# Optimization experiments

Measured on AMD Instinct MI355X. Metric: run time of the kernel, lower is better.

Reference implementation:

```python
"""Hybrid bidirectional encoder layer stack (parallel gated branches), applied to two request groups with shared weights.

Each layer: adaLN-modulated RMSNorm -> ONE combined input projection whose columns are partitioned into
  branch A (windowed GQA, +-128 tokens, per-head sink logit, ALiBi): q, k, v, SiLU gate path
  branch B (multi-head latent attention, DeepSeek-V3 style, decoupled rotary key): q latent, kv latent, rotary key, SiLU gate path
  merge gates: one per-channel sigmoid gate (D_MODEL wide) per branch.
Each branch output * silu(gate path) is projected to D_MODEL, the two are merged by the sigmoid gates,
then one output projection; residual add scaled by the adaLN gate. One final RMSNorm.

Inputs:  x_prompt (BATCH, SEQ, D_MODEL), x_sample (DEC_BATCH, DEC_SEQ, D_MODEL),
         c_prompt (BATCH, D_MODEL), c_sample (DEC_BATCH, D_MODEL), weights stacked over DEPTH.
Outputs: (y_prompt (BATCH, SEQ, D_MODEL), y_sample (DEC_BATCH, DEC_SEQ, D_MODEL)).
"""
import jax
import jax.numpy as jnp
from jax import lax

D_MODEL = 1024
BATCH = 4
SEQ = 4096
DEPTH = 1
DEC_BATCH = 2
DEC_SEQ = 16384

HEAD_DIM = 64
A_HEADS = D_MODEL // 128
A_KV_HEADS = 2
A_GROUP = A_HEADS // A_KV_HEADS
A_WIDTH = A_HEADS * HEAD_DIM
A_KV_WIDTH = A_KV_HEADS * HEAD_DIM
WINDOW = 128
BLOCK = 128
B_HEADS = D_MODEL // 128
Q_LORA = 3 * D_MODEL // 8
KV_LORA = D_MODEL // 4
NOPE_DIM = 64
ROPE_DIM = 32
V_DIM = 64
B_WIDTH = B_HEADS * V_DIM
ROPE_THETA = 10000.0
EPS = 1e-6

IN_WIDTHS = (A_WIDTH, A_KV_WIDTH, A_KV_WIDTH, A_WIDTH, Q_LORA, KV_LORA, ROPE_DIM, B_WIDTH, 2 * D_MODEL)
IN_SPLITS = tuple(sum(IN_WIDTHS[: i + 1]) for i in range(len(IN_WIDTHS) - 1))
D_IN = sum(IN_WIDTHS)


def rms_norm(x, gain):
    x32 = x.astype(jnp.float32)
    y = x32 * lax.rsqrt(jnp.mean(x32 * x32, axis=-1, keepdims=True) + EPS)
    return (y * gain.astype(jnp.float32)).astype(x.dtype)


def alibi_slopes(n):
    start = 2.0 ** (-8.0 / n)
    return start ** jnp.arange(1, n + 1, dtype=jnp.float32)


def rope_tables(S, dtype):
    inv = 1.0 / (ROPE_THETA ** (jnp.arange(0, ROPE_DIM, 2, dtype=jnp.float32) / ROPE_DIM))
    ang = jnp.arange(S, dtype=jnp.float32)[:, None] * inv[None, :]
    return jnp.cos(ang).astype(dtype), jnp.sin(ang).astype(dtype)


def apply_rope(x, cos, sin):
    x1, x2 = jnp.split(x, 2, axis=-1)
    return jnp.concatenate([x1 * cos - x2 * sin, x1 * sin + x2 * cos], axis=-1)


def windowed_gqa(q, k, v, sink):
    """Bidirectional banded GQA: |t - s| <= WINDOW, ALiBi penalty, per-head sink logit.
    q (B,S,A_WIDTH), k/v (B,S,A_KV_WIDTH), sink (A_HEADS,) -> (B,S,A_WIDTH)."""
    B, S, _ = q.shape
    nb = S // BLOCK
    q = q.reshape(B, nb, BLOCK, A_KV_HEADS, A_GROUP, HEAD_DIM) * (HEAD_DIM ** -0.5)
    pad = ((0, 0), (BLOCK, BLOCK), (0, 0), (0, 0))
    kp = jnp.pad(k.reshape(B, S, A_KV_HEADS, HEAD_DIM), pad).reshape(B, nb + 2, BLOCK, A_KV_HEADS, HEAD_DIM)
    vp = jnp.pad(v.reshape(B, S, A_KV_HEADS, HEAD_DIM), pad).reshape(B, nb + 2, BLOCK, A_KV_HEADS, HEAD_DIM)
    kb = jnp.concatenate([kp[:, :-2], kp[:, 1:-1], kp[:, 2:]], axis=2)
    vb = jnp.concatenate([vp[:, :-2], vp[:, 1:-1], vp[:, 2:]], axis=2)
    s = jnp.einsum("bnqhgd,bnkhd->bnhgqk", q, kb).astype(jnp.float32)
    qi = jnp.arange(BLOCK)
    kj = jnp.arange(3 * BLOCK)
    rel = kj[None, :] - BLOCK - qi[:, None]
    kpos = jnp.arange(nb)[:, None] * BLOCK - BLOCK + kj[None, :]
    valid = (jnp.abs(rel) <= WINDOW)[None] & ((kpos >= 0) & (kpos < S))[:, None, :]
    dist = jnp.abs(rel).astype(jnp.float32)
    bias = (-alibi_slopes(A_HEADS)[:, None, None] * dist[None]).reshape(A_KV_HEADS, A_GROUP, BLOCK, 3 * BLOCK)
    s = jnp.where(valid[None, :, None, None], s + bias[None, None], -1e30)
    sink_l = sink.astype(jnp.float32).reshape(A_KV_HEADS, A_GROUP)[None, None, :, :, None, None]
    m = jnp.maximum(jnp.max(s, axis=-1, keepdims=True), sink_l)
    p = jnp.exp(s - m)
    denom = jnp.sum(p, axis=-1, keepdims=True) + jnp.exp(sink_l - m)
    p = (p / denom).astype(vb.dtype)
    o = jnp.einsum("bnhgqk,bnkhd->bnqhgd", p, vb)
    return o.reshape(B, S, A_WIDTH)


def mla(cq, ckv, kr, g_q, w_uq, g_kv, w_ukv):
    """Multi-head latent attention, bidirectional, swept over 128-query blocks.
    cq (B,S,Q_LORA), ckv (B,S,KV_LORA), kr (B,S,ROPE_DIM) -> (B,S,B_WIDTH)."""
    B, S, _ = cq.shape
    nb = S // BLOCK
    q = (rms_norm(cq, g_q) @ w_uq).reshape(B, S, B_HEADS, NOPE_DIM + ROPE_DIM)
    q_nope, q_rope = q[..., :NOPE_DIM], q[..., NOPE_DIM:]
    kv = (rms_norm(ckv, g_kv) @ w_ukv).reshape(B, S, B_HEADS, NOPE_DIM + V_DIM)
    k_nope, v = kv[..., :NOPE_DIM], kv[..., NOPE_DIM:]
    cos, sin = rope_tables(S, cq.dtype)
    q_rope = apply_rope(q_rope, cos[:, None, :], sin[:, None, :])
    k_rope = apply_rope(kr, cos, sin)
    scale = (NOPE_DIM + ROPE_DIM) ** -0.5
    q = jnp.concatenate([q_nope, q_rope], axis=-1) * scale
    k = jnp.concatenate([k_nope, jnp.broadcast_to(k_rope[:, :, None, :], (B, S, B_HEADS, ROPE_DIM))], axis=-1)
    qb = q.reshape(B, nb, BLOCK, B_HEADS, NOPE_DIM + ROPE_DIM).transpose(1, 0, 2, 3, 4)

    def attend(q_blk):
        s = jnp.einsum("bqhd,bkhd->bhqk", q_blk, k).astype(jnp.float32)
        p = jax.nn.softmax(s, axis=-1).astype(v.dtype)
        return jnp.einsum("bhqk,bkhd->bqhd", p, v)

    o = lax.map(attend, qb)
    return o.transpose(1, 0, 2, 3, 4).reshape(B, S, B_WIDTH)


def encoder_layer(x, c, w_ada, b_ada, g_norm, w_in, g_q, w_uq, g_kv, w_ukv, sink, w_oa, w_ob, w_out):
    mod = jax.nn.silu(c) @ w_ada + b_ada
    shift, scale, gate_res = jnp.split(mod, 3, axis=-1)
    h = rms_norm(x, g_norm) * (1.0 + scale[:, None, :]) + shift[:, None, :]
    proj = h @ w_in
    qa, ka, va, za, cq, ckv, kr, zb, gm = jnp.split(proj, IN_SPLITS, axis=-1)
    ya = windowed_gqa(qa, ka, va, sink) * jax.nn.silu(za)
    yb = mla(cq, ckv, kr, g_q, w_uq, g_kv, w_ukv) * jax.nn.silu(zb)
    ga, gb = jnp.split(jax.nn.sigmoid(gm), 2, axis=-1)
    merged = ga * (ya @ w_oa) + gb * (yb @ w_ob)
    return x + gate_res[:, None, :] * (merged @ w_out)


def setup_inputs(seed: int = 0) -> dict:
    key = jax.random.key(seed)
    ks = jax.random.split(key, 20)
    f32 = jnp.float32
    nrm = lambda k, shape, s: jax.random.normal(k, shape, f32) * s
    return {
        "x_prompt": nrm(ks[0], (BATCH, SEQ, D_MODEL), 1.0),
        "x_sample": nrm(ks[1], (DEC_BATCH, DEC_SEQ, D_MODEL), 1.0),
        "c_prompt": nrm(ks[2], (BATCH, D_MODEL), 1.0),
        "c_sample": nrm(ks[3], (DEC_BATCH, D_MODEL), 1.0),
        "w_ada": nrm(ks[4], (DEPTH, D_MODEL, 3 * D_MODEL), 0.5 * D_MODEL ** -0.5),
        "b_ada": nrm(ks[5], (DEPTH, 3 * D_MODEL), 0.01),
        "g_norm": 1.0 + nrm(ks[6], (DEPTH, D_MODEL), 0.01),
        "w_in": nrm(ks[7], (DEPTH, D_MODEL, D_IN), D_MODEL ** -0.5),
        "g_q": 1.0 + nrm(ks[8], (DEPTH, Q_LORA), 0.01),
        "w_uq": nrm(ks[9], (DEPTH, Q_LORA, B_HEADS * (NOPE_DIM + ROPE_DIM)), Q_LORA ** -0.5),
        "g_kv": 1.0 + nrm(ks[10], (DEPTH, KV_LORA), 0.01),
        "w_ukv": nrm(ks[11], (DEPTH, KV_LORA, B_HEADS * (NOPE_DIM + V_DIM)), KV_LORA ** -0.5),
        "sink": nrm(ks[12], (DEPTH, A_HEADS), 0.5),
        "w_oa": nrm(ks[13], (DEPTH, A_WIDTH, D_MODEL), A_WIDTH ** -0.5),
        "w_ob": nrm(ks[14], (DEPTH, B_WIDTH, D_MODEL), B_WIDTH ** -0.5),
        "w_out": nrm(ks[15], (DEPTH, D_MODEL, D_MODEL), D_MODEL ** -0.5),
        "g_final": 1.0 + nrm(ks[16], (D_MODEL,), 0.01),
    }


def reference(x_prompt, x_sample, c_prompt, c_sample, w_ada, b_ada, g_norm, w_in, g_q, w_uq, g_kv, w_ukv,
              sink, w_oa, w_ob, w_out, g_final):
    def trunk(x, c):
        for l in range(DEPTH):
            x = encoder_layer(x, c, w_ada[l], b_ada[l], g_norm[l], w_in[l], g_q[l], w_uq[l], g_kv[l], w_ukv[l],
                              sink[l], w_oa[l], w_ob[l], w_out[l])
        return rms_norm(x, g_final)

    y_prompt = trunk(x_prompt, c_prompt)
    y_sample = trunk(x_sample, c_sample)
    return (y_prompt, y_sample)
```

## Files before the change

kernel.hip:

```cpp
#include <hip/hip_runtime.h>
#include <hip/hip_cooperative_groups.h>
#include <cstdio>
#include <cstdint>
namespace cg = cooperative_groups;

#ifndef MK_N_LAUNCHES
#define MK_N_LAUNCHES 1
#endif

constexpr int DM = 1024;
constexpr int NB_P = 4, S_P = 4096, NB_S = 2, S_S = 16384;
constexpr int M_P = NB_P * S_P, M_S = NB_S * S_S, M = M_P + M_S;
constexpr int D_IN = 4512, N_IN = 4608;
constexpr int NBATCH = NB_P + NB_S;
constexpr float EPS = 1e-6f;
constexpr float LOG2E = 1.4426950408889634f;
constexpr float QA_SCALE = 0.125f * LOG2E;
constexpr float QB_SCALE = 0.10206207261596575f * LOG2E;

constexpr size_t MiB = 1u << 20;
constexpr size_t WS_MOD = 0;
constexpr size_t MOD_BYTES = (size_t)NBATCH * 3 * DM * 4;
constexpr size_t WS_KMAX = WS_MOD + MOD_BYTES;
constexpr size_t ZERO_BYTES = MOD_BYTES + 256;
// ... 285 lines not shown
    const int keyn = (r32 >> 1) & 7, keyr = (r32 >> 2) & 3;
#pragma unroll
    for (int d0 = 0; d0 < 4; ++d0) { const int off = r32 * 128 + (((2 * d0 + hi) ^ keyn) << 4);
        const bf16x8 b0 = *reinterpret_cast<const bf16x8*>(Kn_s + off), b1 = *reinterpret_cast<const bf16x8*>(Kn_s + off + 32 * 128);
        p0 = __builtin_amdgcn_mfma_f32_32x32x16_bf16(b0, qr[d0], p0, 0, 0, 0);
        p1 = __builtin_amdgcn_mfma_f32_32x32x16_bf16(b1, qr[d0], p1, 0, 0, 0); }
    if constexpr (DQK == 96) {
#pragma unroll
        for (int d0 = 0; d0 < 2; ++d0) { const int off = r32 * 64 + (((2 * d0 + hi) ^ keyr) << 4);
            const bf16x8 b0 = *reinterpret_cast<const bf16x8*>(Kr_s + off), b1 = *reinterpret_cast<const bf16x8*>(Kr_s + off + 32 * 64);
            p0 = __builtin_amdgcn_mfma_f32_32x32x16_bf16(b0, qr[4 + d0], p0, 0, 0, 0);
            p1 = __builtin_amdgcn_mfma_f32_32x32x16_bf16(b1, qr[4 + d0], p1, 0, 0, 0); }
    }
}
template <bool WIN> __device__ __forceinline__ void partialSM(f32x16& p0, f32x16& p1, float& m_reg, float& alpha, int drel, float slope2, int hi) {
    if constexpr (WIN) {
#pragma unroll
        for (int r = 0; r < 16; ++r) { const int d0_ = drel + crow(r, hi), d1_ = d0_ + 32; const float a0 = fabsf((float)d0_), a1 = fabsf((float)d1_);
            p0[r] = (a0 <= 128.f) ? p0[r] - slope2 * a0 : -1e30f; p1[r] = (a1 <= 128.f) ? p1[r] - slope2 * a1 : -1e30f; }
    }
    float pmax = p0[0];
#pragma unroll
    for (int r = 1; r < 16; ++r) pmax = fmaxf(pmax, p0[r]);
#pragma unroll
    for (int r = 0; r < 16; ++r) pmax = fmaxf(pmax, p1[r]);
    { auto rr = __builtin_amdgcn_permlane32_swap(__float_as_uint(pmax), __float_as_uint(pmax), false, false); pmax = fmaxf(__uint_as_float(rr[0]), __uint_as_float(rr[1])); }
    float mn;
    if (__builtin_expect(__all(pmax - m_reg <= THR2), 1)) { mn = m_reg; alpha = 1.f; }
    else { mn = fmaxf(m_reg, pmax); alpha = __builtin_amdgcn_exp2f(m_reg - mn); m_reg = mn; }
#pragma unroll
    for (int r = 0; r < 16; ++r) { p0[r] = p0[r] - mn; p1[r] = p1[r] - mn; }
#pragma unroll
    for (int r = 0; r < 16; ++r) p0[r] = __builtin_amdgcn_exp2f(p0[r]);
}
__device__ __forceinline__ void finishSM(f32x16& p0, f32x16& p1, float alpha, float& l_reg, bf16x8& pa0, bf16x8& pa1, bf16x8& pa2, bf16x8& pa3) {
#pragma unroll
    for (int r = 0; r < 16; ++r) p1[r] = __builtin_amdgcn_exp2f(p1[r]);
    float ps = 0;
#pragma unroll
    for (int r = 0; r < 16; ++r) ps += p0[r];
#pragma unroll
    for (int r = 0; r < 16; ++r) ps += p1[r];
    { auto rr = __builtin_amdgcn_permlane32_swap(__float_as_uint(ps), __float_as_uint(ps), false, false); ps = __uint_as_float(rr[0]) + __uint_as_float(rr[1]); }
    l_reg = l_reg * alpha + ps;
#define PK4(P, BASE, OUT) do { unsigned a0 = cvt_pk_bf16(P[BASE + 0], P[BASE + 1]), a1 = cvt_pk_bf16(P[BASE + 2], P[BASE + 3]);   \
    unsigned b0 = cvt_pk_bf16(P[BASE + 4], P[BASE + 5]), b1 = cvt_pk_bf16(P[BASE + 6], P[BASE + 7]);                              \
    auto r0 = __builtin_amdgcn_permlane32_swap(a0, b0, false, false); auto r1 = __builtin_amdgcn_permlane32_swap(a1, b1, false, false); \
    u32x4 w = {r0[0], r1[0], r0[1], r1[1]}; OUT = *reinterpret_cast<bf16x8*>(&w); } while (0)
    PK4(p0, 0, pa0); PK4(p0, 8, pa1); PK4(p1, 0, pa2); PK4(p1, 8, pa3);
#undef PK4
}

template <int DQK, bool WIN>
__device__ __forceinline__ void attn_unit(const bf16_t* __restrict__ Qb, int ldq, const bf16_t* __restrict__ Kn, int ldk, const bf16_t* __restrict__ Kr,
                                          const bf16_t* __restrict__ Vh, int ldv, const bf16_t* __restrict__ Zb, int ldz, bf16_t* __restrict__ Ob, int ldo,
                                          int t0, int NT, int qpos0, float slope2, float sink2, char* lds) {
    constexpr int ND0 = DQK / 16;
    int tid = threadIdx.x; asm volatile("" : "+v"(tid));
    const int wid = __builtin_amdgcn_readfirstlane(tid >> 6), lane = tid & 63, r32 = lane & 31, hi = lane >> 5;
    char* V_lds = lds + OFF_V; char* Kn_lds = lds + OFF_KN; char* Kr_lds = lds + OFF_KR;
    float* ws = (float*)(lds + OFF_WS) + wid * 64; float* li_l = ws; float* al_l = ws + 32;
    float m_reg = WIN ? sink2 : -1e30f, l_reg = WIN ? 1.f : 0.f; f32x16 o[2] = {}; bf16x8 qr[ND0];
    const bf16_t* Qw = Qb + (size_t)(wid * QBLK + r32) * ldq + hi * 8;
#pragma unroll
    for (int d0 = 0; d0 < ND0; ++d0) qr[d0] = *reinterpret_cast<const bf16x8*>(Qw + d0 * 16);
    const int sr = tid >> 3, sc = (tid & 7) * 8;
    const int vst = v_st(sr, sc), knst = sr * 128 + (((tid & 7) ^ ((sr >> 1) & 7)) << 4);
    const int rr_ = (tid >> 2) & 63, rc_ = tid & 3, krst = rr_ * 64 + ((rc_ ^ ((rr_ >> 2) & 3)) << 4);
    const bool do_kr = (DQK == 96) && (wid < 4);
    const int vb0 = (int)(uintptr_t)V_lds + v_rd_base(lane);
    const int qposl = qpos0 + wid * QBLK + r32;
    struct { bf16x8 vs, ks, rs; } st_[2];
    const bf16_t* Vp = Vh + (size_t)t0 * KVBLK * ldv + (size_t)sr * ldv + sc;
    const bf16_t* Kp = Kn + (size_t)t0 * KVBLK * ldk + (size_t)sr * ldk + sc;
    const bf16_t* Rp = Kr + (size_t)t0 * KVBLK * 32 + (size_t)rr_ * 32 + rc_ * 8;
#define SLOAD(i, t) do { st_[i].vs = *reinterpret_cast<const bf16x8*>(Vp + (size_t)(t) * KVBLK * ldv); st_[i].ks = *reinterpret_cast<const bf16x8*>(Kp + (size_t)(t) * KVBLK * ldk); \
        if (do_kr) st_[i].rs = *reinterpret_cast<const bf16x8*>(Rp + (size_t)(t) * KVBLK * 32); } while (0)
#define SWRITE(b, i) do { *(bf16x8*)(V_lds + (b) * SHM_V + vst) = st_[i].vs; *(bf16x8*)(Kn_lds + (b) * SHM_KN + knst) = st_[i].ks; \
        if (do_kr) *(bf16x8*)(Kr_lds + (b) * SHM_KR + krst) = st_[i].rs; } while (0)
#define SWAIT() do { if (do_kr) asm volatile("s_waitcnt vmcnt(3)" ::: "memory"); else asm volatile("s_waitcnt vmcnt(2)" ::: "memory"); } while (0)
#define RESC(a) do { if (__any((a) < 1.f)) { if (hi == 0) al_l[r32] = (a); asm volatile("s_waitcnt lgkmcnt(0)" ::: "memory"); \
        _Pragma("unroll") for (int d = 0; d < 2; ++d) _Pragma("unroll") for (int r = 0; r < 16; ++r) o[d][r] *= al_l[crow(r, hi)]; } } while (0)
#define DREL(t) ((t0 + (t)) * KVBLK - qposl)
    f32x16 pA0, pA1, pB0, pB1; float alA, alB; bf16x8 pa0, pa1, pa2, pa3;
    SLOAD(0, 0); asm volatile("s_waitcnt vmcnt(0)" ::: "memory"); SWRITE(0, 0); __syncthreads();
    qkt<DQK>(pA0, pA1, Kn_lds, Kr_lds, qr, r32, hi); partialSM<WIN>(pA0, pA1, m_reg, alA, DREL(0), slope2, hi);
    SLOAD(1, 1); if (2 < NT) SLOAD(0, 2);
    SWAIT(); SWRITE(1, 1); __syncthreads();
    for (int j = 1; j + 1 < NT; j += 2) {
        SBAR(); qkt<DQK>(pB0, pB1, Kn_lds + SHM_KN, Kr_lds + SHM_KR, qr, r32, hi);
        finishSM(pA0, pA1, alA, l_reg, pa0, pa1, pa2, pa3); SBAR();
        SLOAD(1, j + 2); SBAR();
        pv_d0(o, vb0, pa0, pa1, pa2, pa3); partialSM<WIN>(pB0, pB1, m_reg, alB, DREL(j), slope2, hi);
        __syncthreads(); SWAIT(); SWRITE(0, 0);
        RESC(alB); __syncthreads();
        SBAR(); qkt<DQK>(pA0, pA1, Kn_lds, Kr_lds, qr, r32, hi);
        finishSM(pB0, pB1, alB, l_reg, pa0, pa1, pa2, pa3); SBAR();
        if (j + 3 < NT) SLOAD(0, j + 3); SBAR();
        pv_d0(o, vb0 + SHM_V, pa0, pa1, pa2, pa3); partialSM<WIN>(pA0, pA1, m_reg, alA, DREL(j + 1), slope2, hi);
        __syncthreads(); SWAIT(); SWRITE(1, 1);
        RESC(alA); __syncthreads();
    }
    SBAR(); qkt<DQK>(pB0, pB1, Kn_lds + SHM_KN, Kr_lds + SHM_KR, qr, r32, hi);
    finishSM(pA0, pA1, alA, l_reg, pa0, pa1, pa2, pa3); SBAR();
    pv_d0(o, vb0, pa0, pa1, pa2, pa3); partialSM<WIN>(pB0, pB1, m_reg, alB, DREL(NT - 1), slope2, hi);
    __syncthreads(); RESC(alB);
    finishSM(pB0, pB1, alB, l_reg, pa0, pa1, pa2, pa3); SBAR();
    pv_d0(o, vb0 + SHM_V, pa0, pa1, pa2, pa3);
    if (hi == 0) li_l[r32] = l_reg; asm volatile("s_waitcnt lgkmcnt(0)" ::: "memory");
#pragma unroll
    for (int r = 0; r < 16; ++r) { const int orow = wid * QBLK + crow(r, hi); const float rl = __builtin_amdgcn_rcpf(li_l[crow(r, hi)]);
#pragma unroll
        for (int d0 = 0; d0 < 2; ++d0) { const float z = __uint_as_float((unsigned)Zb[(size_t)orow * ldz + d0 * 32 + r32] << 16);
            const unsigned w = cvt_pk_bf16(o[d0][r] * rl * z, 0.f); Ob[(size_t)orow * ldo + d0 * 32 + r32] = (bf16_t)(w & 0xffffu); } }
    __syncthreads();
#undef SLOAD
#undef SWRITE
#undef SWAIT
#undef RESC
#undef DREL
}
#undef SBAR
}

namespace mla {
constexpr int NW = 8, KSLOT = 12288, VSLOT = 8192, NKS = 4, NVS = 3;
constexpr int LDS_K = 0, LDS_V = NKS * KSLOT, LDS_WS = LDS_V + NVS * VSLOT, LDS_OST = LDS_WS + NW * 256, LDS_BYTES = LDS_OST + NW * 4096;
#define SBAR() __builtin_amdgcn_sched_barrier(0)
#define PIN(x) asm volatile("" : "+v"(x))
#define MFMA(a, b, c) __builtin_amdgcn_mfma_f32_32x32x16_bf16(a, b, c, 0, 0, 0)
#define WAIT_BAR(N) asm volatile("s_waitcnt vmcnt(" #N ") lgkmcnt(0)\n\ts_barrier" ::: "memory")
__device__ __forceinline__ int crow(int r, int hi) { return (r & 3) + 8 * (r >> 2) + 4 * hi; }
__device__ __forceinline__ unsigned cvtpk(float lo, float hi) { unsigned r; asm("v_cvt_pk_bf16_f32 %0, %1, %2" : "=v"(r) : "v"(lo), "v"(hi)); return r; }
__device__ __forceinline__ void glds16(const void* g, unsigned lds_base) {
    unsigned sv; asm volatile("s_mov_b32 %0, m0\n\ts_mov_b32 m0, %2\n\ts_nop 0\n\tglobal_load_lds_dwordx4 %1, off\n\ts_mov_b32 m0, %0" : "=&s"(sv) : "v"(g), "s"(lds_base) : "memory"); }
typedef __attribute__((address_space(3))) const char* lds_cptr;
typedef short v4i16_t __attribute__((ext_vector_type(4)));
__device__ __forceinline__ bf16x8 kld(lds_cptr p) { return *(const __attribute__((address_space(3))) bf16x8*)p; }
__device__ __forceinline__ s16x4 vtr(lds_cptr p) { return __builtin_bit_cast(s16x4, __builtin_amdgcn_ds_read_tr16_b64_v4i16((__attribute__((address_space(3))) v4i16_t*)p)); }

__device__ __forceinline__ void mla_unit(const bf16_t* __restrict__ Qu, const bf16_t* __restrict__ Knh, const bf16_t* __restrict__ Krs, const bf16_t* __restrict__ Vhh,
                                         const bf16_t* __restrict__ Zu, bf16_t* __restrict__ Ou, int NT, float kmax, char* lds) {
    int tid = threadIdx.x; asm volatile("" : "+v"(tid));
    const int lane = tid & 63, r32 = lane & 31, hi = lane >> 5; const int wid = __builtin_amdgcn_readfirstlane(tid >> 6); const bool wlow = wid < 4;
    const unsigned lds0 = (unsigned)(uintptr_t)lds; float* wsf = (float*)(lds + LDS_WS) + wid * 64;
    const bf16_t* ksrc = Knh + (size_t)lane * 512 + wid * 8;
    const bf16_t* rsrc = Krs + (size_t)lane * 32 + (wid & 3) * 8;
    const bf16_t* vsrc = Vhh + (size_t)(16 * (wid & 3) + (lane >> 2)) * 512 + (wid >> 2) * 32 + (lane & 3) * 8;
    const unsigned kdst = lds0 + LDS_K + wid * 1024, rdst = lds0 + LDS_K + (8 + (wid & 3)) * 1024, vdst = lds0 + LDS_V + wid * 1024;
#define DMA_K(t, slot) do { glds16(ksrc + (size_t)(t) * 64 * 512, (unsigned)__builtin_amdgcn_readfirstlane(kdst + (slot))); \
        if (wlow) glds16(rsrc + (size_t)(t) * 64 * 32, (unsigned)__builtin_amdgcn_readfirstlane(rdst + (slot))); } while (0)
#define DMA_V(t, slot) glds16(vsrc + (size_t)(t) * 64 * 512, (unsigned)__builtin_amdgcn_readfirstlane(vdst + (slot)))
#define WAITB(NHI, NLO) do { if (wlow) { WAIT_BAR(NLO); } else { WAIT_BAR(NHI); } } while (0)
    const lds_cptr vp0 = (lds_cptr)lds + LDS_V + ((lane >> 4) & 1) * 32 + (lane & 3) * 8 + (4 * hi + ((lane & 15) >> 2)) * 64;
    const lds_cptr kp0 = (lds_cptr)lds + LDS_K + hi * 1024 + r32 * 16;
    DMA_K(0, 0); DMA_V(0, 0); DMA_K(1, KSLOT);
    bf16x8 qr[6];
    const bf16_t* Qw = Qu + (size_t)(wid * 32 + r32) * 768 + hi * 8;
#pragma unroll
    for (int d0 = 0; d0 < 6; ++d0) qr[d0] = *reinterpret_cast<const bf16x8*>(Qw + d0 * 16);
    DMA_K(2, 2 * KSLOT);
    float qs = 0.f;
#pragma unroll
    for (int d0 = 0; d0 < 6; ++d0)
#pragma unroll
        for (int e = 0; e < 8; ++e) { const float v = __uint_as_float((unsigned)(unsigned short)qr[d0][e] << 16); qs += v * v; }
    { auto rr = __builtin_amdgcn_permlane32_swap(__float_as_uint(qs), __float_as_uint(qs), false, false); qs = __uint_as_float(rr[0]) + __uint_as_float(rr[1]); }
    const float mrow = sqrtf(qs) * kmax * 1.001f + 1e-3f;
    f32x16 negm;
#pragma unroll
    for (int r = 0; r < 16; ++r) negm[r] = -mrow;
    PIN(negm);
    float l_reg = 0.f; f32x16 o[2]; o[0] = f32x16{}; o[1] = f32x16{};
    f32x16 pA0, pA1, pB0, pB1; bf16x8 kf[12]; s16x4 vlo[8], vhi[8]; u32x4 pw0, pw1, pw2, pw3;
    int vs_prev = 0, vs_cur = 0, vs_next = VSLOT;
#define ROT() do { vs_prev = vs_cur; vs_cur = vs_next; vs_next = (vs_next == 2 * VSLOT) ? 0 : vs_next + VSLOT; } while (0)
#define KS(t) (((t) & 3) * KSLOT)
#define EX(v) __builtin_amdgcn_exp2f(v)
    WAITB(3, 5);
#pragma unroll
    for (int i = 0; i < 12; ++i) kf[i] = kld(kp0 + (i >> 1) * 2048 + (i & 1) * 512);
    pA0 = MFMA(kf[0], qr[0], negm); pA1 = MFMA(kf[1], qr[0], negm);
#pragma unroll
    for (int d0 = 1; d0 < 6; ++d0) { pA0 = MFMA(kf[2 * d0], qr[d0], pA0); pA1 = MFMA(kf[2 * d0 + 1], qr[d0], pA1); }
#pragma unroll
    for (int r = 0; r < 16; ++r) { pA0[r] = EX(pA0[r]); pA1[r] = EX(pA1[r]); }
    WAIT_BAR(0);
    DMA_K(3, 3 * KSLOT); DMA_V(1, VSLOT); ROT();
    kf[0] = kld(kp0 + KS(1)); kf[1] = kld(kp0 + KS(1) + 512);
#define PKW(P, i) cvtpk(P[i], P[i + 1])
#define PAF(k) __builtin_bit_cast(bf16x8, pw##k)
// ... 80 lines not shown
}
#undef SBAR
#undef PIN
#undef MFMA
#undef WAIT_BAR
}

constexpr int NWAVES = 8;
constexpr int LDS_BYTES = 147456;
static_assert(pg8::STAGE_BYTES <= 131072 && att::LDS_BYTES <= 131072 && mla::LDS_BYTES <= 131072, "LDS map");

struct Params { const float* in[17]; float* out; unsigned char* ws; int ph_lo, ph_hi; };

__device__ const double ROPE_INV[16] = {1.0, 0.5623413251903491, 0.31622776601683794, 0.1778279410038923, 0.1, 0.05623413251903491, 0.03162277660168379, 0.01778279410038923,
                                        0.01, 0.005623413251903491, 0.0031622776601683794, 0.0017782794100389228, 0.001, 0.0005623413251903491, 0.00031622776601683794, 0.00017782794100389227};

__device__ __forceinline__ unsigned f2bf(float f) { unsigned u = __builtin_bit_cast(unsigned, f); return (u + 0x7fffu + ((u >> 16) & 1u)) >> 16; }
__device__ __forceinline__ unsigned pk2(float lo, float hi) { return f2bf(lo) | (f2bf(hi) << 16); }

__device__ __forceinline__ int wsrc_col(int kind, int n, float& cs) {
    cs = 1.f;
    if (kind == 0) {
        if (n < 1280) { if (n < 512) cs = QA_SCALE; return n; }
        if (n < 1792) return n - 1280 + 1952;
        if (n < 2432) return n - 1792 + 1280;
        if (n < 2464) { const int j = n - 2432; return 1920 + (j >> 1) + 16 * (j & 1); }
        if (n < 2560) return -1;
        return n - 2560 + 2464;
    } else if (kind == 1) {
        cs = QB_SCALE; const int h = n / 96, d = n % 96;
        if (d < 64) return h * 96 + d;
        const int j = d - 64; return h * 96 + 64 + (j >> 1) + 16 * (j & 1);
    } else if (kind == 2) {
        if (n < 512) return (n >> 6) * 128 + (n & 63);
        const int q = n - 512; return (q >> 6) * 128 + 64 + (q & 63);
    }
    return n;
}
__device__ __forceinline__ void transpose_item(const float* W, int K, int Nsrc, int Ndst, int kind, const float* kgain, bf16_t* WT, LAS float* scr, int item, int lane) {
    const int nblk = Ndst / 32, kb = item / nblk, nb = item % nblk, k0 = 64 * kb, n0 = 32 * nb;
    float cs; const int src = wsrc_col(kind, n0 + (lane & 31), cs);
#pragma unroll 8
    for (int i = 0; i < 32; ++i) { const int kk = 2 * i + (lane >> 5); float v = 0.f;
        if (src >= 0) { v = W[(size_t)(k0 + kk) * Nsrc + src] * cs; if (kgain) v *= kgain[k0 + kk]; }
        scr[kk * 33 + (lane & 31)] = v; }
    asm volatile("s_waitcnt lgkmcnt(0)" ::: "memory");
    const int c = lane & 7;
#pragma unroll
    for (int j = 0; j < 4; ++j) { const int n = (lane >> 3) + 8 * j; const LAS float* s = scr + (8 * c) * 33 + n;
        u32x4 o; o.x = pk2(s[0 * 33], s[1 * 33]); o.y = pk2(s[2 * 33], s[3 * 33]); o.z = pk2(s[4 * 33], s[5 * 33]); o.w = pk2(s[6 * 33], s[7 * 33]);
        *(u32x4*)(WT + (size_t)(n0 + n) * K + k0 + 8 * c) = o; }
    asm volatile("s_waitcnt lgkmcnt(0)" ::: "memory");
}

__global__ void __launch_bounds__(NWAVES * 64, 2) mk_fwd(Params p) {
    extern __shared__ __attribute__((aligned(16))) unsigned char lds[];
    cg::grid_group grid = cg::this_grid();
    const int G = gridDim.x, bx = blockIdx.x;
    const int vcu = (G % 8 == 0) ? (bx % 8) * (G / 8) + bx / 8 : bx;
    const int NGW = G * NWAVES;
    typedef const __attribute__((address_space(4))) Params* KP;
    const KP PP = (KP)__builtin_amdgcn_kernarg_segment_ptr();
#define PHASE_PTRS() KP q_ = PP; asm volatile("" : "+s"(q_)); unsigned char* ws = q_->ws; (void)ws; \
    const float *x_p = q_->in[0], *x_s = q_->in[1], *c_p = q_->in[2], *c_s = q_->in[3], *w_ada = q_->in[4], *b_ada = q_->in[5], *g_norm = q_->in[6], *w_in = q_->in[7], *g_q = q_->in[8], *w_uq = q_->in[9], \
                *g_kv = q_->in[10], *w_ukv = q_->in[11], *sink = q_->in[12], *w_oa = q_->in[13], *w_ob = q_->in[14], *w_out = q_->in[15], *g_final = q_->in[16]; float* outp = q_->out; \
    (void)x_p; (void)x_s; (void)c_p; (void)c_s; (void)w_ada; (void)b_ada; (void)g_norm; (void)w_in; (void)g_q; (void)w_uq; (void)g_kv; (void)w_ukv; (void)sink; (void)w_oa; (void)w_ob; (void)w_out; (void)g_final; (void)outp; \
    int tid = threadIdx.x; asm volatile("" : "+v"(tid)); const int lane = tid & 63, wave = __builtin_amdgcn_readfirstlane(tid >> 6), gw = vcu * NWAVES + wave; (void)lane; (void)wave; (void)gw; \
    float* mod = (float*)(ws + WS_MOD); f32x2* rope = (f32x2*)(ws + WS_ROPE); (void)mod; (void)rope; \
    bf16_t *Win_t = (bf16_t*)(ws + WS_WIN), *Wuq_t = (bf16_t*)(ws + WS_WUQ), *Wukv_t = (bf16_t*)(ws + WS_WUKV), *Woa_t = (bf16_t*)(ws + WS_WOA), *Wob_t = (bf16_t*)(ws + WS_WOB), *Wout_t = (bf16_t*)(ws + WS_WOUT); \
    (void)Win_t; (void)Wuq_t; (void)Wukv_t; (void)Woa_t; (void)Wob_t; (void)Wout_t; \
    float *RSQ = (float*)(ws + WS_RSQ), *RSKV = (float*)(ws + WS_RSKV); (void)RSQ; (void)RSKV; \
    bf16_t *HB = (bf16_t*)(ws + WS_R1), *YA = (bf16_t*)(ws + WS_R1), *YB = (bf16_t*)(ws + WS_R1 + 48 * MiB); (void)HB; (void)YA; (void)YB; \
    bf16_t *PA = (bf16_t*)(ws + WS_R2), *QB = (bf16_t*)(ws + WS_R2); (void)PA; (void)QB; \
    bf16_t *PZ = (bf16_t*)(ws + WS_R3), *TM = (bf16_t*)(ws + WS_R3); (void)PZ; (void)TM; \
    bf16_t *PC = (bf16_t*)(ws + WS_R4), *KN = (bf16_t*)(ws + WS_KN), *VB = (bf16_t*)(ws + WS_VB), *KR = (bf16_t*)(ws + WS_KR); (void)PC; (void)KN; (void)VB; (void)KR; \
    bf16_t* PG = (bf16_t*)outp; (void)PG;
    const int lo = p.ph_lo, hi = p.ph_hi;
#ifndef PH_MASK
#define PH_MASK 0x3ff
#endif
#define IN(k) (((PH_MASK >> (k)) & 1) && lo <= (k) && (k) < hi)
#define SEAM(k) do { if (IN(k) && IN((k) + 1)) grid.sync(); } while (0)
#ifndef REP_MASK
#define REP_MASK 0x002
#endif
#define REPS(k) (1 + ((REP_MASK >> (k)) & 1))
#define REPSYNC() do { if (rep_) grid.sync(); } while (0)

    if (IN(0)) { PHASE_PTRS();
        LAS float* scr = (LAS float*)((LAS unsigned char*)lds + wave * 16384);
        constexpr int I_IN = (DM / 64) * (N_IN / 32), I_UQ = (384 / 64) * (768 / 32), I_UKV = (256 / 64) * (1024 / 32), I_OA = (512 / 64) * (1024 / 32), I_OUT = (1024 / 64) * (1024 / 32);
        constexpr int NITEMS = I_IN + I_UQ + I_UKV + 2 * I_OA + I_OUT;
        for (int it = gw; it < NITEMS; it += NGW) {
            int r = it;
            if (r < I_IN) { transpose_item(w_in, DM, D_IN, N_IN, 0, nullptr, Win_t, scr, r, lane); continue; } r -= I_IN;
            if (r < I_UQ) { transpose_item(w_uq, 384, 768, 768, 1, g_q, Wuq_t, scr, r, lane); continue; } r -= I_UQ;
            if (r < I_UKV) { transpose_item(w_ukv, 256, 1024, 1024, 2, g_kv, Wukv_t, scr, r, lane); continue; } r -= I_UKV;
            if (r < I_OA) { transpose_item(w_oa, 512, 1024, 1024, 3, nullptr, Woa_t, scr, r, lane); continue; } r -= I_OA;
            if (r < I_OA) { transpose_item(w_ob, 512, 1024, 1024, 3, nullptr, Wob_t, scr, r, lane); continue; } r -= I_OA;
            transpose_item(w_out, 1024, 1024, 1024, 3, nullptr, Wout_t, scr, r, lane);
        }
        for (int it = gw; it < 16 * 48; it += NGW) { const int ks = it / 48, cgp = it % 48, col = cgp * 64 + lane; float a[NBATCH];
#pragma unroll
            for (int b = 0; b < NBATCH; ++b) a[b] = 0.f;
            for (int k = ks * 64; k < ks * 64 + 64; ++k) { const float w = w_ada[(size_t)k * 3 * DM + col];
#pragma unroll
                for (int b = 0; b < NBATCH; ++b) { const float c = (b < NB_P) ? c_p[b * DM + k] : c_s[(b - NB_P) * DM + k]; a[b] += c * sigmoidf_fast(c) * w; } }
#pragma unroll
            for (int b = 0; b < NBATCH; ++b) atomicAdd(mod + b * 3 * DM + col, a[b]);
        }
        for (int e = gw * 64 + lane; e < S_S * 16; e += NGW * 64) { const int pos = e >> 4, i = e & 15;
            const double ang = (double)pos * ROPE_INV[i]; const double n = rint(ang * 0.6366197723675814);
            const double r = (ang - n * 1.5707963267948966) - n * 6.123233995736766e-17; const double r2 = r * r;
            const double sn = r * (1.0 + r2 * (-1.0 / 6 + r2 * (1.0 / 120 + r2 * (-1.0 / 5040 + r2 * (1.0 / 362880 + r2 * (-1.0 / 39916800 + r2 * (1.0 / 6227020800.0)))))));
            const double cn = 1.0 + r2 * (-0.5 + r2 * (1.0 / 24 + r2 * (-1.0 / 720 + r2 * (1.0 / 40320 + r2 * (-1.0 / 3628800 + r2 * (1.0 / 479001600.0))))));
            const int q = (int)((long long)n & 3); double cs_, sn_;
            if (q == 0) { cs_ = cn; sn_ = sn; } else if (q == 1) { cs_ = -sn; sn_ = cn; } else if (q == 2) { cs_ = -cn; sn_ = -sn; } else { cs_ = sn; sn_ = -cn; }
            rope[e] = (f32x2){(float)cs_, (float)sn_}; }
    }
    SEAM(0);
    for (int rep_ = 0; rep_ < REPS(1); ++rep_) { REPSYNC();
    if (IN(1)) { PHASE_PTRS();
        constexpr int RPW = 24;
        for (int base = gw * RPW; base < M; base += NGW * RPW) {
            int cb = -1; f32x4 ga[4], sh[4];
            for (int row = base; row < base + RPW && row < M; ++row) {
                const int b = batch_of_row(row);
                if (b != cb) { cb = b;
#pragma unroll
                    for (int j = 0; j < 4; ++j) { const int c = 4 * lane + 256 * j;
                        const f32x4 sc = *(const f32x4*)(mod + b * 3 * DM + DM + c) + *(const f32x4*)(b_ada + DM + c);
                        sh[j] = *(const f32x4*)(mod + b * 3 * DM + c) + *(const f32x4*)(b_ada + c);
                        ga[j] = *(const f32x4*)(g_norm + c) * (sc + 1.0f); } }
                const float* xr = row < M_P ? x_p + (size_t)row * DM : x_s + (size_t)(row - M_P) * DM;
                f32x4 v[4]; float s = 0.f;
#pragma unroll
                for (int j = 0; j < 4; ++j) { v[j] = *(const f32x4*)(xr + 4 * lane + 256 * j); s += (v[j].x * v[j].x + v[j].y * v[j].y) + (v[j].z * v[j].z + v[j].w * v[j].w); }
                const float rstd = 1.0f / sqrtf(wave_sum(s) * (1.f / DM) + EPS);
#pragma unroll
                for (int j = 0; j < 4; ++j) { const f32x4 h = v[j] * rstd * ga[j] + sh[j]; u32x2 w; w.x = cvt_pk_bf16(h.x, h.y); w.y = cvt_pk_bf16(h.z, h.w);
                    *(u32x2*)(HB + (size_t)row * DM + 4 * lane + 256 * j) = w; }
            }
        }
    }
    }
    SEAM(1);
    for (int rep_ = 0; rep_ < REPS(2); ++rep_) { REPSYNC();
    if (IN(2)) { PHASE_PTRS();
        pg8::Gemm g{HB, Win_t, M, N_IN, DM, DM}; pg8::StaticOrder S; S.init(M, N_IN, G, bx);
        pg8::EpiProj E{PA, PZ, PC, PG};
        pg8::gemm_phase<pg8::EpiProj, 1024, 1024>((LAS unsigned char*)lds, g, S, E);
    }
    }
    SEAM(2);
    for (int rep_ = 0; rep_ < REPS(3); ++rep_) { REPSYNC();
    if (IN(3)) { PHASE_PTRS();
        for (int row = gw; row < M; row += NGW) {
            const bf16_t* pr = PC + (size_t)row * 768;
            const u32x4 a = *(const u32x4*)(pr + lane * 8); u32x4 b = (u32x4){0u, 0u, 0u, 0u};
            if (lane < 20) b = *(const u32x4*)(pr + 512 + lane * 8);
            float sa = 0.f, sb = 0.f;
#pragma unroll
            for (int e = 0; e < 4; ++e) { const float l0 = bf_lo(a[e]), h0 = bf_hi(a[e]); sa += l0 * l0 + h0 * h0; }
            if (lane < 16) {
#pragma unroll
                for (int e = 0; e < 4; ++e) { const float l0 = bf_lo(b[e]), h0 = bf_hi(b[e]); sb += l0 * l0 + h0 * h0; } }
            float sq = (lane < 48) ? sa : 0.f, skv = (lane < 48) ? 0.f : sa; skv += sb;
            sq = wave_sum(sq); skv = wave_sum(skv);
            if (lane == 0) { RSQ[row] = 1.0f / sqrtf(sq * (1.f / 384.f) + EPS); RSKV[row] = 1.0f / sqrtf(skv * (1.f / 256.f) + EPS); }
            if (lane >= 16 && lane < 20) { const int i0 = (lane - 16) * 4; const f32x4* tp = (const f32x4*)(rope + (size_t)pos_of_row(row) * 16 + i0); const f32x4 c0 = tp[0], c1 = tp[1];
                const float x0 = bf_lo(b.x), y0 = bf_hi(b.x), x1 = bf_lo(b.y), y1 = bf_hi(b.y), x2 = bf_lo(b.z), y2 = bf_hi(b.z), x3 = bf_lo(b.w), y3 = bf_hi(b.w);
                u32x4 w; w.x = cvt_pk_bf16(x0 * c0[0] - y0 * c0[1], x0 * c0[1] + y0 * c0[0]); w.y = cvt_pk_bf16(x1 * c0[2] - y1 * c0[3], x1 * c0[3] + y1 * c0[2]);
                w.z = cvt_pk_bf16(x2 * c1[0] - y2 * c1[1], x2 * c1[1] + y2 * c1[0]); w.w = cvt_pk_bf16(x3 * c1[2] - y3 * c1[3], x3 * c1[3] + y3 * c1[2]);
                *(u32x4*)(KR + (size_t)row * 32 + (lane - 16) * 8) = w; }
        }
        for (int U = vcu; U < (M / 256) * 8; U += G) { const int rb = U >> 3, h = U & 7, kvh = h >> 2; const int row0 = rb * 256;
            const int S = row0 < M_P ? S_P : S_S; const int qpos0 = pos_of_row(row0); const int seq0 = row0 - qpos0;
            const int ks = qpos0 - 128 < 0 ? 0 : qpos0 - 128, ke = qpos0 + 384 > S ? S : qpos0 + 384;
            const float slope2 = exp2f(-(float)(h + 1)) * LOG2E, sink2 = sink[h] * LOG2E;
            att::attn_unit<64, true>(PA + (size_t)row0 * 768 + h * 64, 768, PA + (size_t)seq0 * 768 + 512 + kvh * 64, 768, nullptr, PA + (size_t)seq0 * 768 + 640 + kvh * 64, 768,
                                     PZ + (size_t)row0 * 1024 + h * 64, 1024, YA + (size_t)row0 * 512 + h * 64, 512, ks / 64, (ke - ks) / 64, qpos0, slope2, sink2, (char*)lds);
        }
    }
    }
    SEAM(3);
    for (int rep_ = 0; rep_ < REPS(4); ++rep_) { REPSYNC();
    if (IN(4)) { PHASE_PTRS();
#ifndef NO_Q
        { pg8::Gemm g{PC, Wuq_t, M, 768, 384, 768}; pg8::StaticOrder S; S.init(M, 768, G, bx); pg8::EpiQ E{QB, RSQ, rope};
          pg8::gemm_phase<pg8::EpiQ, 384, 768>((LAS unsigned char*)lds, g, S, E); }
#endif
#ifndef NO_KV
        { pg8::Gemm g{PC + 384, Wukv_t, M, 1024, 256, 768}; pg8::StaticOrder S; S.init(M, 1024, G, bx); pg8::EpiKV E{KN, VB, RSKV};
          pg8::gemm_phase<pg8::EpiKV, 256, 768>((LAS unsigned char*)lds, g, S, E); }
#endif
    }
    }
    SEAM(4);
    for (int rep_ = 0; rep_ < REPS(5); ++rep_) { REPSYNC();
    if (IN(5)) { PHASE_PTRS();
        { unsigned* KMAX = (unsigned*)(ws + WS_KMAX); constexpr int RPW = 24;
          for (int base = gw * RPW; base < M; base += NGW * RPW) { int cb = -1; float mx = 0.f;
            for (int row = base; row < base + RPW && row < M; ++row) { const int b = batch_of_row(row);
                if (b != cb) { if (cb >= 0 && (lane & 7) == 0) atomicMax(KMAX + cb * 8 + (lane >> 3), __float_as_uint(mx)); cb = b; mx = 0.f; }
                const u32x4 a = *(const u32x4*)(KN + (size_t)row * 512 + lane * 8); const u32x4 r4 = *(const u32x4*)(KR + (size_t)row * 32 + (lane & 3) * 8);
                float sn = 0.f, sr = 0.f;
#pragma unroll
                for (int e = 0; e < 4; ++e) { const float l0 = bf_lo(a[e]), h0 = bf_hi(a[e]), l1 = bf_lo(r4[e]), h1 = bf_hi(r4[e]); sn += l0 * l0 + h0 * h0; sr += l1 * l1 + h1 * h1; }
                sn += __shfl_xor(sn, 1); sn += __shfl_xor(sn, 2); sn += __shfl_xor(sn, 4); sr += __shfl_xor(sr, 1); sr += __shfl_xor(sr, 2);
                mx = fmaxf(mx, sn + sr); }
            if (cb >= 0 && (lane & 7) == 0) atomicMax(KMAX + cb * 8 + (lane >> 3), __float_as_uint(mx)); }
        }
        grid.sync();
        for (int U = vcu; U < 1536; U += G) {
            int row0, seq0, S, h, b;
            if (U < 1024) { const int i = U >> 8, v = U & 255, xcd = v >> 5, c = v & 31; const int bh = 2 * xcd + (i >> 1), qb = (i & 1) * 32 + c; b = bh >> 3; h = bh & 7;
                S = S_S; seq0 = M_P + b * S_S; row0 = seq0 + qb * 256; b += NB_P; }
            else { const int U2 = U - 1024; const int j = U2 >> 8, v = U2 & 255, xcd = v >> 5, c = v & 31; const int bh = 4 * xcd + 2 * j + (c >> 4), qb = c & 15; b = bh >> 3; h = bh & 7;
                S = S_P; seq0 = b * S_P; row0 = seq0 + qb * 256; }
            const float kmax = sqrtf(__uint_as_float(__hip_atomic_load((unsigned*)(ws + WS_KMAX) + b * 8 + h, __ATOMIC_RELAXED, __HIP_MEMORY_SCOPE_AGENT)));
            mla::mla_unit(QB + (size_t)row0 * 768 + h * 96, KN + (size_t)seq0 * 512 + h * 64, KR + (size_t)seq0 * 32, VB + (size_t)seq0 * 512 + h * 64,
                          PZ + (size_t)row0 * 1024 + 512 + h * 64, YB + (size_t)row0 * 512 + h * 64, S / 64, kmax, (char*)lds);
        }
    }
    }
    SEAM(5);
    for (int rep_ = 0; rep_ < REPS(6); ++rep_) { REPSYNC();
    if (IN(6)) { PHASE_PTRS(); pg8::Gemm g{YA, Woa_t, M, 1024, 512, 512}; pg8::StaticOrder S; S.init(M, 1024, G, bx); pg8::EpiGate<true> E{TM, PG, 0};
        pg8::gemm_phase<pg8::EpiGate<true>, 512, 512>((LAS unsigned char*)lds, g, S, E); }
    SEAM(6);
    if (IN(7)) { PHASE_PTRS(); pg8::Gemm g{YB, Wob_t, M, 1024, 512, 512}; pg8::StaticOrder S; S.init(M, 1024, G, bx); pg8::EpiGate<false> E{TM, PG, 1024};
        pg8::gemm_phase<pg8::EpiGate<false>, 512, 512>((LAS unsigned char*)lds, g, S, E); }
    SEAM(7);
    }
    for (int rep_ = 0; rep_ < REPS(8); ++rep_) { REPSYNC();
    if (IN(8)) { PHASE_PTRS(); pg8::Gemm g{TM, Wout_t, M, 1024, 1024, 1024}; pg8::StaticOrder S; S.init(M, 1024, G, bx); pg8::EpiOut E{x_p, x_s, outp, mod, b_ada};
        pg8::gemm_phase<pg8::EpiOut, 1024, 1024>((LAS unsigned char*)lds, g, S, E); }
    SEAM(8);
    if (IN(9)) { PHASE_PTRS();
        f32x4 gf[4];
#pragma unroll
        for (int j = 0; j < 4; ++j) gf[j] = *(const f32x4*)(g_final + 4 * lane + 256 * j);
        for (int row = gw; row < M; row += NGW) { float* orow = outp + (size_t)row * DM; f32x4 v[4]; float s = 0.f;
#pragma unroll
            for (int j = 0; j < 4; ++j) { v[j] = *(const f32x4*)(orow + 4 * lane + 256 * j); s += (v[j].x * v[j].x + v[j].y * v[j].y) + (v[j].z * v[j].z + v[j].w * v[j].w); }
            const float rstd = 1.0f / sqrtf(wave_sum(s) * (1.f / DM) + EPS);
#pragma unroll
            for (int j = 0; j < 4; ++j) *(f32x4*)(orow + 4 * lane + 256 * j) = v[j] * rstd * gf[j];
        }
    }
    }
#undef IN
#undef SEAM
#undef PHASE_PTRS
}

extern "C" void kernel_launch(void* const* d_in, const int* in_sizes, int n_in, void* d_out, int out_size, void* d_ws, size_t ws_size, hipStream_t stream) {
    static int grid = 0;
    if (grid == 0) {
        if (n_in != 17 || out_size != M * DM || ws_size < WS_END) { fprintf(stderr, "kernel_launch: unexpected shapes: n_in %d out %d ws %zu (need %zu)\n", n_in, out_size, ws_size, (size_t)WS_END); grid = -1; return; }
        int dev = 0, cus = 0, per_cu = 0;
        hipGetDevice(&dev); hipDeviceGetAttribute(&cus, hipDeviceAttributeMultiprocessorCount, dev);
        if (hipFuncSetAttribute((const void*)mk_fwd, hipFuncAttributeMaxDynamicSharedMemorySize, LDS_BYTES) != hipSuccess) { fprintf(stderr, "kernel_launch: hipFuncSetAttribute failed\n"); grid = -1; return; }
        if (hipOccupancyMaxActiveBlocksPerMultiprocessor(&per_cu, (const void*)mk_fwd, NWAVES * 64, LDS_BYTES) != hipSuccess || per_cu < 1) { fprintf(stderr, "kernel_launch: occupancy query says %d\n", per_cu); per_cu = 1; }
        (void)hipGetLastError();
        grid = cus;
    }
    if (grid < 0) return;
    hipMemsetAsync((char*)d_ws + WS_MOD, 0, ZERO_BYTES, stream);
    Params p{};
    for (int i = 0; i < 17; ++i) p.in[i] = (const float*)d_in[i];
    p.out = (float*)d_out; p.ws = (unsigned char*)d_ws;
#if MK_N_LAUNCHES == 1
    p.ph_lo = 0; p.ph_hi = 10;
    void* args[] = {&p};
    hipError_t e = hipLaunchCooperativeKernel((const void*)mk_fwd, dim3(grid), dim3(NWAVES * 64), args, LDS_BYTES, stream);
    if (e != hipSuccess) fprintf(stderr, "cooperative launch failed: %s (grid %d)\n", hipGetErrorString(e), grid);
#else
    for (int ph = 0; ph < 10; ++ph) { p.ph_lo = ph; p.ph_hi = ph + 1; hipLaunchKernelGGL(mk_fwd, dim3(grid), dim3(NWAVES * 64), LDS_BYTES, stream, p); }
#endif
}
```

Measured before the change: 3.071 ms.

## Skip out-of-window attention tiles, drop repeated norm phase, process two rows per wave

In the windowed attention loop, each wave now skips QK^T, softmax and PV work for KV tiles that lie entirely outside its ±128 window, while keeping the shared loads and barriers. The default repeat mask no longer re-runs the input-norm phase twice. Both RMSNorm passes now handle two rows per wave iteration so more loads are in flight. Risks include extra branch divergence, and the rescale-factor reset must be correct for skipped tiles.

```diff
diff --git a/kernel.hip b/kernel.hip
--- a/kernel.hip
+++ b/kernel.hip
@@ -391,31 +391,36 @@
 #define RESC(a) do { if (__any((a) < 1.f)) { if (hi == 0) al_l[r32] = (a); asm volatile("s_waitcnt lgkmcnt(0)" ::: "memory"); \
         _Pragma("unroll") for (int d = 0; d < 2; ++d) _Pragma("unroll") for (int r = 0; r < 16; ++r) o[d][r] *= al_l[crow(r, hi)]; } } while (0)
 #define DREL(t) ((t0 + (t)) * KVBLK - qposl)
-    f32x16 pA0, pA1, pB0, pB1; float alA, alB; bf16x8 pa0, pa1, pa2, pa3;
+    f32x16 pA0, pA1, pB0, pB1; float alA = 1.f, alB = 1.f; bf16x8 pa0, pa1, pa2, pa3;
+    const int wq_lo = qpos0 + wid * QBLK - 128, wq_hi = qpos0 + wid * QBLK + QBLK - 1 + 128;
+#define ACT(t) (!WIN || (((t0 + (t)) * KVBLK + KVBLK - 1 >= wq_lo) && ((t0 + (t)) * KVBLK <= wq_hi)))
     SLOAD(0, 0); asm volatile("s_waitcnt vmcnt(0)" ::: "memory"); SWRITE(0, 0); __syncthreads();
-    qkt<DQK>(pA0, pA1, Kn_lds, Kr_lds, qr, r32, hi); partialSM<WIN>(pA0, pA1, m_reg, alA, DREL(0), slope2, hi);
+    if (ACT(0)) { qkt<DQK>(pA0, pA1, Kn_lds, Kr_lds, qr, r32, hi); partialSM<WIN>(pA0, pA1, m_reg, alA, DREL(0), slope2, hi); }
     SLOAD(1, 1); if (2 < NT) SLOAD(0, 2);
     SWAIT(); SWRITE(1, 1); __syncthreads();
     for (int j = 1; j + 1 < NT; j += 2) {
-        SBAR(); qkt<DQK>(pB0, pB1, Kn_lds + SHM_KN, Kr_lds + SHM_KR, qr, r32, hi);
-        finishSM(pA0, pA1, alA, l_reg, pa0, pa1, pa2, pa3); SBAR();
+        const bool a0 = ACT(j - 1), a1 = ACT(j), a2 = ACT(j + 1);
+        SBAR(); if (a1) qkt<DQK>(pB0, pB1, Kn_lds + SHM_KN, Kr_lds + SHM_KR, qr, r32, hi);
+        if (a0) finishSM(pA0, pA1, alA, l_reg, pa0, pa1, pa2, pa3); SBAR();
         SLOAD(1, j + 2); SBAR();
-        pv_d0(o, vb0, pa0, pa1, pa2, pa3); partialSM<WIN>(pB0, pB1, m_reg, alB, DREL(j), slope2, hi);
+        if (a0) pv_d0(o, vb0, pa0, pa1, pa2, pa3); alB = 1.f; if (a1) partialSM<WIN>(pB0, pB1, m_reg, alB, DREL(j), slope2, hi);
         __syncthreads(); SWAIT(); SWRITE(0, 0);
         RESC(alB); __syncthreads();
-        SBAR(); qkt<DQK>(pA0, pA1, Kn_lds, Kr_lds, qr, r32, hi);
-        finishSM(pB0, pB1, alB, l_reg, pa0, pa1, pa2, pa3); SBAR();
+        SBAR(); if (a2) qkt<DQK>(pA0, pA1, Kn_lds, Kr_lds, qr, r32, hi);
+        if (a1) finishSM(pB0, pB1, alB, l_reg, pa0, pa1, pa2, pa3); SBAR();
         if (j + 3 < NT) SLOAD(0, j + 3); SBAR();
-        pv_d0(o, vb0 + SHM_V, pa0, pa1, pa2, pa3); partialSM<WIN>(pA0, pA1, m_reg, alA, DREL(j + 1), slope2, hi);
+        if (a1) pv_d0(o, vb0 + SHM_V, pa0, pa1, pa2, pa3); alA = 1.f; if (a2) partialSM<WIN>(pA0, pA1, m_reg, alA, DREL(j + 1), slope2, hi);
         __syncthreads(); SWAIT(); SWRITE(1, 1);
         RESC(alA); __syncthreads();
     }
-    SBAR(); qkt<DQK>(pB0, pB1, Kn_lds + SHM_KN, Kr_lds + SHM_KR, qr, r32, hi);
-    finishSM(pA0, pA1, alA, l_reg, pa0, pa1, pa2, pa3); SBAR();
-    pv_d0(o, vb0, pa0, pa1, pa2, pa3); partialSM<WIN>(pB0, pB1, m_reg, alB, DREL(NT - 1), slope2, hi);
+    { const bool a0 = ACT(NT - 2), a1 = ACT(NT - 1);
+    SBAR(); if (a1) qkt<DQK>(pB0, pB1, Kn_lds + SHM_KN, Kr_lds + SHM_KR, qr, r32, hi);
+    if (a0) finishSM(pA0, pA1, alA, l_reg, pa0, pa1, pa2, pa3); SBAR();
+    if (a0) pv_d0(o, vb0, pa0, pa1, pa2, pa3); alB = 1.f; if (a1) partialSM<WIN>(pB0, pB1, m_reg, alB, DREL(NT - 1), slope2, hi);
     __syncthreads(); RESC(alB);
-    finishSM(pB0, pB1, alB, l_reg, pa0, pa1, pa2, pa3); SBAR();
-    pv_d0(o, vb0 + SHM_V, pa0, pa1, pa2, pa3);
+    if (a1) { finishSM(pB0, pB1, alB, l_reg, pa0, pa1, pa2, pa3); SBAR();
+    pv_d0(o, vb0 + SHM_V, pa0, pa1, pa2, pa3); } }
+#undef ACT
     if (hi == 0) li_l[r32] = l_reg; asm volatile("s_waitcnt lgkmcnt(0)" ::: "memory");
 #pragma unroll
     for (int r = 0; r < 16; ++r) { const int orow = wid * QBLK + crow(r, hi); const float rl = __builtin_amdgcn_rcpf(li_l[crow(r, hi)]);
@@ -662,7 +667,7 @@
 #define IN(k) (((PH_MASK >> (k)) & 1) && lo <= (k) && (k) < hi)
 #define SEAM(k) do { if (IN(k) && IN((k) + 1)) grid.sync(); } while (0)
 #ifndef REP_MASK
-#define REP_MASK 0x002
+#define REP_MASK 0
 #endif
 #define REPS(k) (1 + ((REP_MASK >> (k)) & 1))
 #define REPSYNC() do { if (rep_) grid.sync(); } while (0)
@@ -704,7 +709,7 @@
         constexpr int RPW = 24;
         for (int base = gw * RPW; base < M; base += NGW * RPW) {
             int cb = -1; f32x4 ga[4], sh[4];
-            for (int row = base; row < base + RPW && row < M; ++row) {
+            for (int row = base; row < base + RPW && row < M; row += 2) {
                 const int b = batch_of_row(row);
                 if (b != cb) { cb = b;
 #pragma unroll
@@ -713,13 +718,17 @@
                         sh[j] = *(const f32x4*)(mod + b * 3 * DM + c) + *(const f32x4*)(b_ada + c);
                         ga[j] = *(const f32x4*)(g_norm + c) * (sc + 1.0f); } }
                 const float* xr = row < M_P ? x_p + (size_t)row * DM : x_s + (size_t)(row - M_P) * DM;
-                f32x4 v[4]; float s = 0.f;
-#pragma unroll
-                for (int j = 0; j < 4; ++j) { v[j] = *(const f32x4*)(xr + 4 * lane + 256 * j); s += (v[j].x * v[j].x + v[j].y * v[j].y) + (v[j].z * v[j].z + v[j].w * v[j].w); }
-                const float rstd = 1.0f / sqrtf(wave_sum(s) * (1.f / DM) + EPS);
-#pragma unroll
-                for (int j = 0; j < 4; ++j) { const f32x4 h = v[j] * rstd * ga[j] + sh[j]; u32x2 w; w.x = cvt_pk_bf16(h.x, h.y); w.y = cvt_pk_bf16(h.z, h.w);
-                    *(u32x2*)(HB + (size_t)row * DM + 4 * lane + 256 * j) = w; }
+                f32x4 v[2][4]; float s0 = 0.f, s1 = 0.f;
+#pragma unroll
+                for (int j = 0; j < 4; ++j) { v[0][j] = *(const f32x4*)(xr + 4 * lane + 256 * j); v[1][j] = *(const f32x4*)(xr + DM + 4 * lane + 256 * j); }
+#pragma unroll
+                for (int j = 0; j < 4; ++j) { s0 += (v[0][j].x * v[0][j].x + v[0][j].y * v[0][j].y) + (v[0][j].z * v[0][j].z + v[0][j].w * v[0][j].w);
+                                              s1 += (v[1][j].x * v[1][j].x + v[1][j].y * v[1][j].y) + (v[1][j].z * v[1][j].z + v[1][j].w * v[1][j].w); }
+                const float r0 = 1.0f / sqrtf(wave_sum(s0) * (1.f / DM) + EPS), r1 = 1.0f / sqrtf(wave_sum(s1) * (1.f / DM) + EPS);
+#pragma unroll
+                for (int j = 0; j < 4; ++j) { const f32x4 h0 = v[0][j] * r0 * ga[j] + sh[j], h1 = v[1][j] * r1 * ga[j] + sh[j]; u32x2 w0, w1;
+                    w0.x = cvt_pk_bf16(h0.x, h0.y); w0.y = cvt_pk_bf16(h0.z, h0.w); w1.x = cvt_pk_bf16(h1.x, h1.y); w1.y = cvt_pk_bf16(h1.z, h1.w);
+                    *(u32x2*)(HB + (size_t)row * DM + 4 * lane + 256 * j) = w0; *(u32x2*)(HB + (size_t)(row + 1) * DM + 4 * lane + 256 * j) = w1; }
             }
         }
     }
@@ -821,12 +830,15 @@
         f32x4 gf[4];
 #pragma unroll
         for (int j = 0; j < 4; ++j) gf[j] = *(const f32x4*)(g_final + 4 * lane + 256 * j);
-        for (int row = gw; row < M; row += NGW) { float* orow = outp + (size_t)row * DM; f32x4 v[4]; float s = 0.f;
-#pragma unroll
-            for (int j = 0; j < 4; ++j) { v[j] = *(const f32x4*)(orow + 4 * lane + 256 * j); s += (v[j].x * v[j].x + v[j].y * v[j].y) + (v[j].z * v[j].z + v[j].w * v[j].w); }
-            const float rstd = 1.0f / sqrtf(wave_sum(s) * (1.f / DM) + EPS);
-#pragma unroll
-            for (int j = 0; j < 4; ++j) *(f32x4*)(orow + 4 * lane + 256 * j) = v[j] * rstd * gf[j];
+        for (int row = 2 * gw; row < M; row += 2 * NGW) { float* orow = outp + (size_t)row * DM; f32x4 v[2][4]; float s0 = 0.f, s1 = 0.f;
+#pragma unroll
+            for (int j = 0; j < 4; ++j) { v[0][j] = *(const f32x4*)(orow + 4 * lane + 256 * j); v[1][j] = *(const f32x4*)(orow + DM + 4 * lane + 256 * j); }
+#pragma unroll
+            for (int j = 0; j < 4; ++j) { s0 += (v[0][j].x * v[0][j].x + v[0][j].y * v[0][j].y) + (v[0][j].z * v[0][j].z + v[0][j].w * v[0][j].w);
+                                          s1 += (v[1][j].x * v[1][j].x + v[1][j].y * v[1][j].y) + (v[1][j].z * v[1][j].z + v[1][j].w * v[1][j].w); }
+            const float r0 = 1.0f / sqrtf(wave_sum(s0) * (1.f / DM) + EPS), r1 = 1.0f / sqrtf(wave_sum(s1) * (1.f / DM) + EPS);
+#pragma unroll
+            for (int j = 0; j < 4; ++j) { *(f32x4*)(orow + 4 * lane + 256 * j) = v[0][j] * r0 * gf[j]; *(f32x4*)(orow + DM + 4 * lane + 256 * j) = v[1][j] * r1 * gf[j]; }
         }
     }
     }
```

Result: faster. 2.975 ms (-3.1%).
